# Optimization experiments

Hardware: AMD Instinct MI355X
Metric: run time of the kernel (lower is better)

The kernel has to match this reference:

```python
"""One inference step of a hybrid diffusion / flow-matching backbone (DEPTH layers, shared weights).

Every layer: adaLN-modulated sandwich-RMSNorm sub-layer of parallel head groups
(windowed GQA attention with sink | multi-scale pooling | Conformer conv), all
fed by one combined input projection and merged by one output projection,
then an adaLN-modulated sandwich-RMSNorm squared-ReLU MLP.

Inputs:
  x_prompt (BATCH, SEQ, D_MODEL)           context tokens of new requests (group i)
  x_sample (DEC_BATCH, DEC_SEQ, D_MODEL)   noisy latent tokens, grid rows = DEC_SEQ // GRID_W (group ii)
  cache_k, cache_v (DEC_BATCH, DEPTH, PAST_LEN, N_KV_HEADS, HEAD_DIM)  cached context keys / values
  c (DEC_BATCH, D_MODEL)                   conditioning vectors of the latent requests
  c_ctx (D_MODEL,)                         learned conditioning vector of context tokens
  per-layer weights stacked on a leading DEPTH axis.
Returns (y_prompt, y_sample, new_k, new_v):
  y_prompt (BATCH, SEQ, D_MODEL), y_sample (DEC_BATCH, DEC_SEQ, D_MODEL),
  new_k, new_v (BATCH, DEPTH, SEQ, N_KV_HEADS, HEAD_DIM)  context keys / values per layer.
"""
import jax, jax.numpy as jnp
from jax import lax

D_MODEL = 2048
BATCH = 32
SEQ = 256
DEPTH = 4
DEC_BATCH = 2
DEC_SEQ = 2048
PAST_LEN = 512

GRID_W = 64
HEAD_DIM = 64
ATTN_W = D_MODEL // 2
N_HEADS = ATTN_W // HEAD_DIM
N_KV_HEADS = 4
GQA_GROUP = N_HEADS // N_KV_HEADS
KV_W = N_KV_HEADS * HEAD_DIM
POOL_W = D_MODEL // 4
POOL_WINDOWS = (2, 4, 8, 16)
POOL_GROUPS = len(POOL_WINDOWS)
POOL_GW = POOL_W // POOL_GROUPS
CONV_W = D_MODEL // 4
CONV_K = 31
MIX_W = ATTN_W + POOL_W + CONV_W
IN_W = ATTN_W + 2 * KV_W + POOL_W + 2 * CONV_W
WINDOW = 128
BLOCK = 128
D_FF = 4 * D_MODEL
ROPE_BASE = 10000.0
EPS = 1e-6
NEG = -1e30


def rms_norm(x, g):
    xf = x.astype(jnp.float32)
    y = xf * lax.rsqrt(jnp.mean(xf * xf, axis=-1, keepdims=True) + EPS)
    return (y * g.astype(jnp.float32)).astype(x.dtype)


def layer_norm(x, g, b):
    xf = x.astype(jnp.float32)
    mu = jnp.mean(xf, axis=-1, keepdims=True)
    var = jnp.mean(jnp.square(xf - mu), axis=-1, keepdims=True)
    y = (xf - mu) * lax.rsqrt(var + EPS)
    return (y * g.astype(jnp.float32) + b.astype(jnp.float32)).astype(x.dtype)


def rope_2d(x, rows):
    half = HEAD_DIM // 2
    quarter = half // 2
    inv_freq = 1.0 / (ROPE_BASE ** (jnp.arange(quarter, dtype=jnp.float32) / quarter))
    row_pos = jnp.repeat(jnp.arange(rows, dtype=jnp.float32), GRID_W)
    col_pos = jnp.tile(jnp.arange(GRID_W, dtype=jnp.float32), rows)

    def rotate(u, pos):
        ang = pos[:, None] * inv_freq[None, :]
        cos = jnp.cos(ang)[None, :, None, :]
        sin = jnp.sin(ang)[None, :, None, :]
        u1, u2 = u[..., :quarter], u[..., quarter:]
        return jnp.concatenate([u1 * cos - u2 * sin, u2 * cos + u1 * sin], axis=-1)

    xf = x.astype(jnp.float32)
    out = jnp.concatenate([rotate(xf[..., :half], row_pos), rotate(xf[..., half:], col_pos)], axis=-1)
    return out.astype(x.dtype)


def sink_softmax(s, sink_b):
    sk = jnp.broadcast_to(sink_b.astype(jnp.float32), s.shape[:-1] + (1,))
    return jax.nn.softmax(jnp.concatenate([s, sk], axis=-1), axis=-1)[..., :-1]


def ctx_attention(q, k, v, sink):
    B, S = q.shape[0], q.shape[1]
    qg = q.reshape(B, S, N_KV_HEADS, GQA_GROUP, HEAD_DIM)
    s = jnp.einsum('bqkgd,bpkd->bkgqp', qg, k).astype(jnp.float32) * (HEAD_DIM ** -0.5)
    p = sink_softmax(s, sink.reshape(1, N_KV_HEADS, GQA_GROUP, 1, 1))
    o = jnp.einsum('bkgqp,bpkd->bqkgd', p.astype(v.dtype), v)
    return o.reshape(B, S, ATTN_W)


def latent_attention(q, k, v, ck, cv, sink):
    B, T = q.shape[0], q.shape[1]
    nb = T // BLOCK
    qb = q.reshape(B, nb, BLOCK, N_KV_HEADS, GQA_GROUP, HEAD_DIM)
    pad = ((0, 0), (BLOCK, BLOCK), (0, 0), (0, 0))
    kp = jnp.pad(k, pad).reshape(B, nb + 2, BLOCK, N_KV_HEADS, HEAD_DIM)
    vp = jnp.pad(v, pad).reshape(B, nb + 2, BLOCK, N_KV_HEADS, HEAD_DIM)
    kw = jnp.concatenate([kp[:, :-2], kp[:, 1:-1], kp[:, 2:]], axis=2)
    vw = jnp.concatenate([vp[:, :-2], vp[:, 1:-1], vp[:, 2:]], axis=2)
    qi = jnp.arange(BLOCK)
    kj = jnp.arange(3 * BLOCK)
    bi = jnp.arange(nb)
    rel = kj[None, :] - BLOCK - qi[:, None]
    kpos = bi[:, None] * BLOCK - BLOCK + kj[None, :]
    valid = (jnp.abs(rel) <= WINDOW)[None] & ((kpos >= 0) & (kpos < T))[:, None, :]
    scale = HEAD_DIM ** -0.5
    s_loc = jnp.einsum('bnqkgd,bnskd->bnkgqs', qb, kw).astype(jnp.float32) * scale
    s_loc = jnp.where(valid[None, :, None, None], s_loc, NEG)
    s_ctx = jnp.einsum('bnqkgd,bpkd->bnkgqp', qb, ck).astype(jnp.float32) * scale
    n_loc = 3 * BLOCK
    p = sink_softmax(jnp.concatenate([s_loc, s_ctx], axis=-1),
                     sink.reshape(1, 1, N_KV_HEADS, GQA_GROUP, 1, 1)).astype(v.dtype)
    o = (jnp.einsum('bnkgqs,bnskd->bnqkgd', p[..., :n_loc], vw)
         + jnp.einsum('bnkgqp,bpkd->bnqkgd', p[..., n_loc:], cv))
    return o.reshape(B, T, ATTN_W)


def pool_mixer(u, w_pool, pool_scale):
    B, S = u.shape[0], u.shape[1]
    uf = u.astype(jnp.float32).reshape(B, S, POOL_GROUPS, POOL_GW)
    cs = jnp.concatenate([jnp.zeros((B, 1, POOL_GROUPS, POOL_GW), jnp.float32),
                          lax.cumsum(uf, axis=1)], axis=1)
    t = jnp.arange(S)
    halfw = jnp.array([w // 2 for w in POOL_WINDOWS])
    wins = jnp.array(POOL_WINDOWS)
    lo = jnp.clip(t[:, None] - halfw[None, :], 0, S)
    hi = jnp.clip(t[:, None] - halfw[None, :] + wins[None, :], 0, S)
    gidx = jnp.arange(POOL_GROUPS)[None, :]
    wsum = cs[:, hi, gidx] - cs[:, lo, gidx]
    mean = wsum / (hi - lo).astype(jnp.float32)[None, :, :, None]
    pooled = (mean - uf).astype(u.dtype)
    y = jnp.einsum('bsgc,gcd->bsgd', pooled, w_pool).reshape(B, S, POOL_W)
    return y * pool_scale


def conv_mixer(u, conv_dw, conv_b, ln_g, ln_b, w_pw):
    a, g = jnp.split(u, 2, axis=-1)
    h = a * jax.nn.sigmoid(g)
    h = lax.conv_general_dilated(h, conv_dw[:, None, :], window_strides=(1,),
                                 padding=[(CONV_K // 2, CONV_K // 2)],
                                 dimension_numbers=('NWC', 'WIO', 'NWC'),
                                 feature_group_count=CONV_W) + conv_b
    h = jax.nn.silu(layer_norm(h, ln_g, ln_b))
    return h @ w_pw


def trunk_layer(x, cvec, ctx_kv, lp):
    mods = jnp.split(jax.nn.silu(cvec) @ lp['w_ada'] + lp['b_ada'], 6, axis=-1)
    sh1, sc1, g1, sh2, sc2, g2 = [m[:, None, :] for m in mods]
    B, S = x.shape[0], x.shape[1]
    h = rms_norm(x, lp['g_pre1']) * (1.0 + sc1) + sh1
    z = h @ lp['w_in']
    o1 = ATTN_W
    o2 = o1 + KV_W
    o3 = o2 + KV_W
    o4 = o3 + POOL_W
    q = z[..., :o1].reshape(B, S, N_HEADS, HEAD_DIM)
    k = z[..., o1:o2].reshape(B, S, N_KV_HEADS, HEAD_DIM)
    v = z[..., o2:o3].reshape(B, S, N_KV_HEADS, HEAD_DIM)
    pu = z[..., o3:o4]
    cu = z[..., o4:]
    if ctx_kv is None:
        attn = ctx_attention(q, k, v, lp['sink'])
        kv_out = (k, v)
    else:
        rows = S // GRID_W
        attn = latent_attention(rope_2d(q, rows), rope_2d(k, rows), v, ctx_kv[0], ctx_kv[1], lp['sink'])
        kv_out = None
    pool = pool_mixer(pu, lp['w_pool'], lp['pool_scale'])
    conv = conv_mixer(cu, lp['conv_dw'], lp['conv_b'], lp['conv_ln_g'], lp['conv_ln_b'], lp['w_conv_pw'])
    mix = jnp.concatenate([attn, pool, conv], axis=-1) @ lp['w_out']
    x = x + g1 * rms_norm(mix, lp['g_post1'])
    h = rms_norm(x, lp['g_pre2']) * (1.0 + sc2) + sh2
    f = jnp.square(jax.nn.relu(h @ lp['w_mlp1'])) @ lp['w_mlp2']
    x = x + g2 * rms_norm(f, lp['g_post2'])
    return x, kv_out


def setup_inputs(seed: int = 0) -> dict:
    key = jax.random.key(seed)
    ks = jax.random.split(key, 24)

    def nrm(k, shape, scale):
        return jax.random.normal(k, shape, jnp.float32) * scale

    return {
        'x_prompt': nrm(ks[0], (BATCH, SEQ, D_MODEL), 1.0),
        'x_sample': nrm(ks[1], (DEC_BATCH, DEC_SEQ, D_MODEL), 1.0),
        'cache_k': nrm(ks[2], (DEC_BATCH, DEPTH, PAST_LEN, N_KV_HEADS, HEAD_DIM), 1.0),
        'cache_v': nrm(ks[3], (DEC_BATCH, DEPTH, PAST_LEN, N_KV_HEADS, HEAD_DIM), 1.0),
        'c': nrm(ks[4], (DEC_BATCH, D_MODEL), 1.0),
        'c_ctx': nrm(ks[5], (D_MODEL,), 1.0),
        'w_ada': nrm(ks[6], (DEPTH, D_MODEL, 6 * D_MODEL), D_MODEL ** -0.5),
        'b_ada': nrm(ks[7], (DEPTH, 6 * D_MODEL), 0.02),
        'g_pre1': 1.0 + nrm(ks[8], (DEPTH, D_MODEL), 0.02),
        'g_post1': 1.0 + nrm(ks[9], (DEPTH, D_MODEL), 0.02),
        'g_pre2': 1.0 + nrm(ks[10], (DEPTH, D_MODEL), 0.02),
        'g_post2': 1.0 + nrm(ks[11], (DEPTH, D_MODEL), 0.02),
        'w_in': nrm(ks[12], (DEPTH, D_MODEL, IN_W), D_MODEL ** -0.5),
        'sink': nrm(ks[13], (DEPTH, N_HEADS), 0.5),
        'w_pool': nrm(ks[14], (DEPTH, POOL_GROUPS, POOL_GW, POOL_GW), POOL_GW ** -0.5),
        'pool_scale': 1.0 + nrm(ks[15], (DEPTH, POOL_W), 0.1),
        'conv_dw': nrm(ks[16], (DEPTH, CONV_K, CONV_W), CONV_K ** -0.5),
        'conv_b': nrm(ks[17], (DEPTH, CONV_W), 0.02),
        'conv_ln_g': 1.0 + nrm(ks[18], (DEPTH, CONV_W), 0.02),
        'conv_ln_b': nrm(ks[19], (DEPTH, CONV_W), 0.02),
        'w_conv_pw': nrm(ks[20], (DEPTH, CONV_W, CONV_W), CONV_W ** -0.5),
        'w_out': nrm(ks[21], (DEPTH, MIX_W, D_MODEL), MIX_W ** -0.5),
        'w_mlp1': nrm(ks[22], (DEPTH, D_MODEL, D_FF), D_MODEL ** -0.5),
        'w_mlp2': nrm(ks[23], (DEPTH, D_FF, D_MODEL), D_FF ** -0.5),
    }


def reference(x_prompt, x_sample, cache_k, cache_v, c, c_ctx, w_ada, b_ada, g_pre1, g_post1,
              g_pre2, g_post2, w_in, sink, w_pool, pool_scale, conv_dw, conv_b, conv_ln_g,
              conv_ln_b, w_conv_pw, w_out, w_mlp1, w_mlp2):
    xp = x_prompt
    xs = x_sample
    cvec_ctx = c_ctx[None, :]
    new_ks = []
    new_vs = []
    for l in range(DEPTH):
        lp = {
            'w_ada': w_ada[l], 'b_ada': b_ada[l],
            'g_pre1': g_pre1[l], 'g_post1': g_post1[l], 'g_pre2': g_pre2[l], 'g_post2': g_post2[l],
            'w_in': w_in[l], 'sink': sink[l], 'w_pool': w_pool[l], 'pool_scale': pool_scale[l],
            'conv_dw': conv_dw[l], 'conv_b': conv_b[l], 'conv_ln_g': conv_ln_g[l],
            'conv_ln_b': conv_ln_b[l], 'w_conv_pw': w_conv_pw[l], 'w_out': w_out[l],
            'w_mlp1': w_mlp1[l], 'w_mlp2': w_mlp2[l],
        }
        xp, (k_l, v_l) = trunk_layer(xp, cvec_ctx, None, lp)
        new_ks.append(k_l)
        new_vs.append(v_l)
        xs, _ = trunk_layer(xs, c, (cache_k[:, l], cache_v[:, l]), lp)
    new_k = jnp.stack(new_ks, axis=1)
    new_v = jnp.stack(new_vs, axis=1)
    return (xp, xs, new_k, new_v)
```

## Files before the change

kernel.hip:

```cpp
#include <hip/hip_runtime.h>
#include <cstdio>
#include <cstdint>

namespace pg8 {
#define PG8_LAS __attribute__((address_space(3)))
typedef unsigned short bf16_t;
typedef short bf16x8 __attribute__((ext_vector_type(8)));
typedef float f32x4 __attribute__((ext_vector_type(4)));
typedef unsigned u32x4 __attribute__((ext_vector_type(4)));
constexpr int BM = 256, BK = 64, HALF = 128, HTB = HALF * BK * 2  , STAGE_BYTES = 8 * HTB, NXCD = 8, WGM = 8;

__host__ __device__ __forceinline__ int lds_byte(int r, int c) { const int st = (r >> 4) * 2 + (c >> 5), rr = r & 15, cc = c & 31, ob = rr * 64 + cc * 2; return st * 1024 + (ob ^ (((ob >> 9) & 1) << 5)); }
__host__ __device__ __forceinline__ void stage_rc(int b, int& R, int& C) { const int st = b / 1024, sb = b % 1024, swz = sb ^ (((sb >> 9) & 1) << 5); R = (st >> 1) * 16 + swz / 64; C = (st & 1) * 32 + (swz % 64) / 2; }
__host__ __device__ __forceinline__ int perm32(int rho) { const int n = rho >> 4, i = rho & 15; return 8 * (i >> 2) + 4 * n + (i & 3); }

struct Unit { int pm, pn, kt0, ktn, part; };
struct Gemm { const bf16_t* A; const bf16_t* Bt; int M, N, K; };

struct StaticOrder {
    int nM, nN, nwg, G, c, nt;
    __host__ __device__ void init(int M, int N, int K, int G_, int c_) { nM = M / BM; nN = N / BM; nwg = nM * nN; G = G_; c = c_; nt = K / BK; }
    __host__ __device__ bool next(int i, Unit& u) const {
        const long L = (long)i * G + c; if (L >= nwg) return false;
        int wgid = (int)L; { const int q = nwg / NXCD, r = nwg % NXCD, xcd = wgid % NXCD, off = wgid / NXCD; wgid = (xcd < r ? xcd * (q + 1) : r * (q + 1) + (xcd - r) * q) + off; }
// ... 95 lines not shown
    const size_t tstep = 2 * hstep;
    const unsigned ldsw = (unsigned)wid * 1024u;
    const int aoff = lds_byte(wr * 64 + fr, fq * 8), boff = lds_byte(wc * 32 + fr, fq * 8);
#define PG8_SA(b, h) (((b) * 2 + (h)) * HTB)
#define PG8_SB(b, h) ((4 + (b) * 2 + (h)) * HTB)
#define PG8_STAGE(bufoff, gbase, voff) do { _Pragma("unroll") for (int _i = 0; _i < 2; ++_i) \
        __builtin_amdgcn_global_load_lds((const unsigned*)((const char*)(gbase) + (voff)[_i]), (PG8_LAS unsigned*)(lds + (bufoff) + ldsw + _i * 8192), 16, 0, 0); } while (0)
#define PG8_LDA(dst, b, h) do { _Pragma("unroll") for (int m = 0; m < 4; ++m) _Pragma("unroll") for (int k = 0; k < 2; ++k) dst[m][k] = *(const PG8_LAS bf16x8*)(lds + PG8_SA(b, h) + aoff + m * 2048 + k * 1024); } while (0)
#define PG8_LDB(dst, b, h) do { _Pragma("unroll") for (int n = 0; n < 2; ++n) _Pragma("unroll") for (int k = 0; k < 2; ++k) dst[n][k] = *(const PG8_LAS bf16x8*)(lds + PG8_SB(b, h) + boff + n * 2048 + k * 1024); } while (0)
#define PG8_MMA(ai, bj, At, Bt) do { __builtin_amdgcn_s_setprio(1); _Pragma("unroll") for (int m = 0; m < 4; ++m) _Pragma("unroll") for (int n = 0; n < 2; ++n) _Pragma("unroll") for (int k = 0; k < 2; ++k) \
        acc[ai][bj][m][n] = __builtin_amdgcn_mfma_f32_16x16x32_bf16(Bt[n][k], At[m][k], acc[ai][bj][m][n], 0, 0, 0); __builtin_amdgcn_s_setprio(0); } while (0)
#define PG8_WAIT_V(n) asm volatile("s_waitcnt vmcnt(" #n ")" ::: "memory")
#define PG8_WAIT_L(n) asm volatile("s_waitcnt lgkmcnt(" #n ")" ::: "memory")
#define PG8_BAR __builtin_amdgcn_s_barrier()
#define PG8_SCHED __builtin_amdgcn_sched_barrier(0)
    Unit cur, nxt; int ui = 0;
    if (!S.next(0, cur)) return;
    f32x4 acc[2][2][4][2];
#pragma unroll
    for (int a = 0; a < 2; ++a)
#pragma unroll
        for (int b = 0; b < 2; ++b)
#pragma unroll
            for (int m = 0; m < 4; ++m)
#pragma unroll
                for (int n = 0; n < 2; ++n) acc[a][b][m][n] = (f32x4){0.f, 0.f, 0.f, 0.f};
    bf16x8 At[4][2], B0[2][2], B1[2][2];
    const char* cA = (const char*)g.A + (size_t)cur.pm * tstep + (size_t)cur.kt0 * kstep; const char* cB = (const char*)g.Bt + (size_t)cur.pn * tstep + (size_t)cur.kt0 * kstep;
    S.a_ready(cur);
    if constexpr (SP2) {
        PG8_STAGE(PG8_SB(0, 0), cB, voffB); PG8_STAGE(PG8_SB(0, 1), cB + hstep, voffB); PG8_STAGE(PG8_SA(0, 0), cA, voffA); PG8_STAGE(PG8_SA(0, 1), cA + hstep, voffA);
        if (wr == 1) PG8_BAR;
        PG8_WAIT_V(2); PG8_BAR;
        PG8_STAGE(PG8_SB(1, 0), cB + kstep, voffB); PG8_STAGE(PG8_SA(1, 0), cA + kstep, voffA); PG8_STAGE(PG8_SB(1, 1), cB + hstep + kstep, voffB);
        PG8_WAIT_V(6); PG8_BAR;
    } else {
        PG8_STAGE(PG8_SB(0, 0), cB, voffB); PG8_STAGE(PG8_SA(0, 0), cA, voffA); PG8_STAGE(PG8_SB(0, 1), cB + hstep, voffB); PG8_STAGE(PG8_SA(0, 1), cA + hstep, voffA);
        if (wr == 1) PG8_BAR;
        PG8_WAIT_V(4); PG8_BAR;
        PG8_STAGE(PG8_SB(1, 0), cB + kstep, voffB); PG8_STAGE(PG8_SA(1, 0), cA + kstep, voffA); PG8_STAGE(PG8_SB(1, 1), cB + hstep + kstep, voffB);
        PG8_WAIT_V(6); PG8_BAR;
    }
    for (;;) {
        const bool has_next = S.next(ui + 1, nxt);
        const char* nA = has_next ? (const char*)g.A + (size_t)nxt.pm * tstep + (size_t)nxt.kt0 * kstep : cA; const char* nB = has_next ? (const char*)g.Bt + (size_t)nxt.pn * tstep + (size_t)nxt.kt0 * kstep : cB;
        const int nt = cur.ktn;
        for (int t = 0; t < nt; t += 2) {
            const bool last = (t == nt - 2);
            const char* a1 = cA + (size_t)(t + 1) * kstep;
            const char* a2 = last ? nA : cA + (size_t)(t + 2) * kstep; const char* b2 = last ? nB : cB + (size_t)(t + 2) * kstep;
            const char* a3 = a2 + kstep; const char* b3 = b2 + kstep;
            if (last && has_next) S.a_ready(nxt);
            if constexpr (SP2) {
            PG8_LDB(B0, 0, 0); PG8_LDB(B1, 0, 1); PG8_SCHED; PG8_LDA(At, 0, 0); PG8_STAGE(PG8_SA(1, 1), a1 + hstep, voffA);
            PG8_WAIT_V(8); PG8_WAIT_L(0); PG8_BAR; PG8_MMA(0, 0, At, B0); PG8_MMA(0, 1, At, B1); PG8_BAR; PG8_SCHED;
            PG8_LDA(At, 0, 1); PG8_STAGE(PG8_SB(0, 0), b2, voffB); PG8_STAGE(PG8_SB(0, 1), b2 + hstep, voffB); PG8_STAGE(PG8_SA(0, 0), a2, voffA);
            PG8_WAIT_V(8); PG8_WAIT_L(0); PG8_BAR; PG8_MMA(1, 0, At, B0); PG8_MMA(1, 1, At, B1); PG8_BAR; PG8_SCHED;
            PG8_LDB(B0, 1, 0); PG8_LDB(B1, 1, 1); PG8_SCHED; PG8_LDA(At, 1, 0); PG8_STAGE(PG8_SA(0, 1), a2 + hstep, voffA);
            PG8_WAIT_V(8); PG8_WAIT_L(0); PG8_BAR; PG8_MMA(0, 0, At, B0); PG8_MMA(0, 1, At, B1); PG8_BAR; PG8_SCHED;
            PG8_LDA(At, 1, 1); PG8_STAGE(PG8_SB(1, 0), b3, voffB); PG8_STAGE(PG8_SB(1, 1), b3 + hstep, voffB); PG8_STAGE(PG8_SA(1, 0), a3, voffA);
            PG8_WAIT_V(8); PG8_WAIT_L(0); PG8_BAR; PG8_MMA(1, 0, At, B0); PG8_MMA(1, 1, At, B1); PG8_BAR; PG8_SCHED;
            } else {
            PG8_LDB(B0, 0, 0); PG8_SCHED; PG8_LDA(At, 0, 0); PG8_STAGE(PG8_SA(1, 1), a1 + hstep, voffA);
            PG8_WAIT_L(8); PG8_BAR; PG8_WAIT_L(0); PG8_MMA(0, 0, At, B0); PG8_BAR; PG8_SCHED;
            PG8_LDB(B1, 0, 1); PG8_STAGE(PG8_SB(0, 0), b2, voffB);
            PG8_BAR; PG8_WAIT_L(0); PG8_MMA(0, 1, At, B1); PG8_BAR;
            PG8_LDA(At, 0, 1); PG8_STAGE(PG8_SA(0, 0), a2, voffA);
            PG8_BAR; PG8_WAIT_L(0); PG8_MMA(1, 0, At, B0); PG8_BAR; PG8_SCHED;
            PG8_STAGE(PG8_SB(0, 1), b2 + hstep, voffB);
            PG8_WAIT_V(6); PG8_BAR; PG8_MMA(1, 1, At, B1); PG8_BAR;
            PG8_LDB(B0, 1, 0); PG8_SCHED; PG8_LDA(At, 1, 0); PG8_STAGE(PG8_SA(0, 1), a2 + hstep, voffA);
            PG8_WAIT_L(8); PG8_BAR; PG8_WAIT_L(0); PG8_MMA(0, 0, At, B0); PG8_BAR; PG8_SCHED;
            PG8_LDB(B1, 1, 1); PG8_STAGE(PG8_SB(1, 0), b3, voffB);
            PG8_BAR; PG8_WAIT_L(0); PG8_MMA(0, 1, At, B1); PG8_BAR;
            PG8_LDA(At, 1, 1); PG8_STAGE(PG8_SA(1, 0), a3, voffA);
            PG8_BAR; PG8_WAIT_L(0); PG8_MMA(1, 0, At, B0); PG8_BAR; PG8_SCHED;
            PG8_STAGE(PG8_SB(1, 1), b3 + hstep, voffB);
            PG8_WAIT_V(6); PG8_BAR; PG8_MMA(1, 1, At, B1); PG8_BAR;
            }
        }
        if constexpr (ALIGN_EPI) { if (wr == 0) PG8_BAR; }
        if constexpr (!Epi::AFTER_DRAIN) { E(acc, cur, wr, wc, fr, fq); S.done(cur); }
        if (!has_next) break;
#pragma unroll
        for (int a = 0; a < 2; ++a)
#pragma unroll
            for (int b = 0; b < 2; ++b)
#pragma unroll
                for (int m = 0; m < 4; ++m)
#pragma unroll
                    for (int n = 0; n < 2; ++n) acc[a][b][m][n] = (f32x4){0.f, 0.f, 0.f, 0.f};
        cur = nxt; cA = nA; cB = nB; ++ui;
        if constexpr (ALIGN_EPI) { if (wr == 1) PG8_BAR; }
    }
    PG8_WAIT_V(0);
    if constexpr (!ALIGN_EPI) { if (wr == 0) PG8_BAR; }
    PG8_BAR;
#undef PG8_SA
#undef PG8_SB
#undef PG8_STAGE
#undef PG8_LDA
#undef PG8_LDB
#undef PG8_MMA
#undef PG8_WAIT_V
#undef PG8_WAIT_L
#undef PG8_BAR
#undef PG8_SCHED
}
}

#ifndef PHASE_MASK
#define PHASE_MASK 0xFFFF
#endif
// ... 448 lines not shown
                vf[0][s] = __builtin_shufflevector(a0, a1, 0, 1, 2, 3, 4, 5, 6, 7); vf[1][s] = __builtin_shufflevector(b0, b1, 0, 1, 2, 3, 4, 5, 6, 7);
            }
#pragma unroll
            for (int t = 0; t < 2; ++t) {
                f32x16 X;
                if (LAT) X = XB;
                else {
#pragma unroll
                    for (int i = 0; i < 16; ++i) X[i] = 0.f; }
#pragma unroll
                for (int s = 0; s < 4; ++s) X = MFMA32(kf[s], q[t][s], X);
                float p[16]; float mx = -3.0e38f;
#pragma unroll
                for (int i = 0; i < 16; ++i) { float v = X[i];
                    p[i] = v; mx = fmaxf(mx, v); }
                mx = fmaxf(mx, __shfl_xor(mx, 32));
                const float mrun_old = mrun[t]; const float mnew = fmaxf(mrun_old, mx * C2), alpha = __builtin_amdgcn_exp2f(mrun_old - mnew);
                float rs = 0.f;
#pragma unroll
                for (int i = 0; i < 16; ++i) { p[i] = __builtin_amdgcn_exp2f(fmaf(p[i], C2, -mnew)); rs += p[i]; }
                rs += __shfl_xor(rs, 32);
                lsum[t] = lsum[t] * alpha + rs; mrun[t] = mnew;
                if (__builtin_amdgcn_ballot_w64(mnew != mrun_old) != 0ull) {
#pragma unroll
                    for (int i = 0; i < 16; ++i) { O[t][0][i] *= alpha; O[t][1][i] *= alpha; } }
                v4u p0, p1;
#pragma unroll
                for (int jj = 0; jj < 4; ++jj) { p0[jj] = pk2(p[2 * jj], p[2 * jj + 1]); p1[jj] = pk2(p[8 + 2 * jj], p[9 + 2 * jj]); }
                const bf16x8 pf0 = __builtin_bit_cast(bf16x8, p0), pf1 = __builtin_bit_cast(bf16x8, p1);
                O[t][0] = MFMA32(vf[0][0], pf0, O[t][0]); O[t][1] = MFMA32(vf[1][0], pf0, O[t][1]);
                O[t][0] = MFMA32(vf[0][1], pf1, O[t][0]); O[t][1] = MFMA32(vf[1][1], pf1, O[t][1]);
            }
            if (LAT) { if (dmask) {
#pragma unroll
                for (int i = 0; i < 16; ++i) XB[i] = 0.f; } }
        }
        if (!has_next) break;
        ci = nci;
    }
#undef ATT_DESC
#undef ATT_LOAD
#pragma unroll
    for (int t = 0; t < 2; ++t) {
        const float inv = 1.0f / lsum[t];
        bf16* op = WSB(WS_MIXCAT) + (size_t)(tq + r) * DM + (hq0 + 2 * t) * 64 + 4 * h;
#pragma unroll
        for (int gi = 0; gi < 4; ++gi) {
            v2u o; o.x = pk2(O[t][0][4 * gi] * inv, O[t][0][4 * gi + 1] * inv); o.y = pk2(O[t][0][4 * gi + 2] * inv, O[t][0][4 * gi + 3] * inv); *(v2u*)(op + 8 * gi) = o;
            v2u o2; o2.x = pk2(O[t][1][4 * gi] * inv, O[t][1][4 * gi + 1] * inv); o2.y = pk2(O[t][1][4 * gi + 2] * inv, O[t][1][4 * gi + 3] * inv); *(v2u*)(op + 32 + 8 * gi) = o2;
        }
    }
}

template <int HW> __device__ __forceinline__ void pool_g(const Args& A, const LAS bf16* RAW, int S, int s0, int t0, int c) {
    constexpr int W = 2 * HW; float u[32 + W];
#pragma unroll
    for (int jj = 0; jj < 32 + W; ++jj) u[jj] = bf2f(RAW[(8 - HW + jj) * 512 + c]);
    float sum = 0.f;
#pragma unroll
    for (int jj = 0; jj < W; ++jj) sum += u[jj];
    const bool interior = (s0 >= HW) && (s0 + 31 + HW <= S);
    bf16* op = WSB(WS_MIXCAT) + (size_t)t0 * DM + 1024 + c;
#pragma unroll
    for (int o = 0; o < 32; ++o) {
        float rc = 1.0f / (float)W;
        if (!interior) { const int so = s0 + o; const int lo = so - HW > 0 ? so - HW : 0, hi = so + HW < S ? so + HW : S; rc = __builtin_amdgcn_rcpf((float)(hi - lo)); }
        const float pooled = fmaf(sum, rc, -u[o + HW]);
        const unsigned pk = pk2(pooled, 0.f); op[(size_t)o * DM] = (bf16)(pk & 0xffffu);
        if (o < 31) sum += u[o + W] - u[o]; }
}
__device__ __forceinline__ void convpool_tile(Frame& F, const Args& A, int layer, int ti) {
    asm volatile("" : "+s"(ti));
    const int t0 = ti * 32; int seq0, S;
    if (t0 < MP) { seq0 = t0 & ~(SEQ_P - 1); S = SEQ_P; } else { seq0 = MP + ((t0 - MP) & ~(SEQ_S - 1)); S = SEQ_S; }
    PHASE_IDS(); const int s0 = t0 - seq0, c = tid;
    LAS bf16* RAW = (LAS bf16*)F.lds;
    __syncthreads();
    const bool prompt = t0 < MP;
    v4u st[6], pf[16];
#pragma unroll
    for (int k = 0; k < 6; ++k) { const int i = tid + 512 * k, row = i >> 6, ch8 = (i & 63) * 8, s = s0 - 8 + row, sc = s < 0 ? 0 : (s >= S ? S - 1 : s);
        st[k] = *(const v4u*)(WSB(WS_Z) + (size_t)(seq0 + sc) * INW + OPU + ch8); }
    if (prompt) {
#pragma unroll
        for (int k = 0; k < 16; ++k) { const int i = tid + 512 * k, row = (i >> 7) < 62 ? (i >> 7) : 61, ch8 = (i & 127) * 8, s = s0 - 15 + row, sc = s < 0 ? 0 : (s >= S ? S - 1 : s);
            pf[k] = *(const v4u*)(WSB(WS_Z) + (size_t)(seq0 + sc) * INW + OCA + ch8); }
    } else {
#pragma unroll
        for (int k = 0; k < 4; ++k) { const int i = tid + 512 * k, row = i >> 7, ch8 = (i & 127) * 8, s = s0 - 15 + row, sc = s < 0 ? 0 : (s >= S ? S - 1 : s);
            const bf16* pp = WSB(WS_ZP) + (size_t)(seq0 - MP + sc) * 1024 + ch8;
#pragma unroll
            for (int qk = 0; qk < 4; ++qk) pf[4 * k + qk] = *(const v4u*)(pp + (size_t)qk * MS * 1024); }
    }
#pragma unroll
    for (int k = 0; k < 6; ++k) { const int i = tid + 512 * k, row = i >> 6, ch8 = (i & 63) * 8, s = s0 - 8 + row; v4u v = st[k]; if (s < 0 || s >= S) v = (v4u){0u, 0u, 0u, 0u}; *(LAS v4u*)(RAW + row * 512 + ch8) = v; }
    __syncthreads();
    switch (c >> 7) { case 0: pool_g<1>(A, RAW, S, s0, t0, c); break; case 1: pool_g<2>(A, RAW, S, s0, t0, c); break; case 2: pool_g<4>(A, RAW, S, s0, t0, c); break; default: pool_g<8>(A, RAW, S, s0, t0, c); break; }
    __syncthreads();
    if (prompt) {
#pragma unroll
        for (int k = 0; k < 16; ++k) { const int i = tid + 512 * k, row = i >> 7, ch8 = (i & 127) * 8, s = s0 - 15 + row; v4u v = pf[k]; if (s < 0 || s >= S) v = (v4u){0u, 0u, 0u, 0u}; if (row < 62) *(LAS v4u*)(RAW + row * 1024 + ch8) = v; }
    } else {
#pragma unroll 1
        for (int kb = 0; kb < 4; ++kb) {
            if (kb > 0) {
#pragma unroll
                for (int k = 0; k < 4; ++k) { const int i = tid + 512 * (4 * kb + k), row = (i >> 7) < 62 ? (i >> 7) : 61, ch8 = (i & 127) * 8, s = s0 - 15 + row, sc = s < 0 ? 0 : (s >= S ? S - 1 : s);
                    const bf16* pp = WSB(WS_ZP) + (size_t)(seq0 - MP + sc) * 1024 + ch8;
#pragma unroll
                    for (int qk = 0; qk < 4; ++qk) pf[4 * k + qk] = *(const v4u*)(pp + (size_t)qk * MS * 1024); }
            }
#pragma unroll
            for (int k = 0; k < 4; ++k) { const int i = tid + 512 * (4 * kb + k), row = i >> 7, ch8 = (i & 127) * 8, s = s0 - 15 + row;
                float acc8[8];
#pragma unroll
                for (int e = 0; e < 8; ++e) acc8[e] = 0.f;
#pragma unroll
                for (int qk = 0; qk < 4; ++qk)
#pragma unroll
                    for (int e = 0; e < 4; ++e) { acc8[2 * e] += bflo(pf[4 * k + qk][e]); acc8[2 * e + 1] += bfhi(pf[4 * k + qk][e]); }
                v4u v; v.x = pk2(acc8[0], acc8[1]); v.y = pk2(acc8[2], acc8[3]); v.z = pk2(acc8[4], acc8[5]); v.w = pk2(acc8[6], acc8[7]);
                if (s < 0 || s >= S) v = (v4u){0u, 0u, 0u, 0u};
                if (row < 62) *(LAS v4u*)(RAW + row * 1024 + ch8) = v; }
        }
    }
    float wt[31], hv[62];
#pragma unroll
    for (int j = 0; j < 31; ++j) wt[j] = conv_dw_[((size_t)layer * 31 + j) * 512 + c];
    const float cb = conv_b_[layer * 512 + c];
    __syncthreads();
#pragma unroll
    for (int jj = 0; jj < 62; ++jj) { const float a = bf2f(RAW[jj * 1024 + c]), g = bf2f(RAW[jj * 1024 + 512 + c]); hv[jj] = a * __builtin_amdgcn_rcpf(1.f + __expf(-g)); }
    float acc[32];
#pragma unroll
    for (int o = 0; o < 32; ++o) { float a = cb;
#pragma unroll
        for (int j = 0; j < 31; ++j) a = fmaf(hv[o + j], wt[j], a);
        acc[o] = a; }
    LAS float* CT = (LAS float*)F.lds;
    __syncthreads();
#pragma unroll
    for (int o = 0; o < 32; ++o) CT[o * 512 + c] = acc[o];
    __syncthreads();
    f32x4 lg0 = *(const f32x4*)(conv_ln_g_ + layer * 512 + 8 * lane), lg1 = *(const f32x4*)(conv_ln_g_ + layer * 512 + 8 * lane + 4);
    f32x4 lb0 = *(const f32x4*)(conv_ln_b_ + layer * 512 + 8 * lane), lb1 = *(const f32x4*)(conv_ln_b_ + layer * 512 + 8 * lane + 4);
#pragma unroll 1
    for (int qq = 0; qq < 4; ++qq) {
        const int o = 4 * wv + qq;
        f32x4 v0 = *(const LAS f32x4*)(CT + o * 512 + 8 * lane), v1 = *(const LAS f32x4*)(CT + o * 512 + 8 * lane + 4);
        const float mu = wave_sum((v0[0] + v0[1]) + (v0[2] + v0[3]) + (v1[0] + v1[1]) + (v1[2] + v1[3])) * (1.0f / 512.0f);
        v0 = v0 - mu; v1 = v1 - mu;
        const float var = wave_sum((v0[0] * v0[0] + v0[1] * v0[1]) + (v0[2] * v0[2] + v0[3] * v0[3]) + (v1[0] * v1[0] + v1[1] * v1[1]) + (v1[2] * v1[2] + v1[3] * v1[3])) * (1.0f / 512.0f);
        const float rstd = __builtin_amdgcn_rsqf(var + EPS);
        f32x4 y0 = v0 * rstd * lg0 + lb0, y1 = v1 * rstd * lg1 + lb1;
#pragma unroll
        for (int e = 0; e < 4; ++e) { y0[e] = y0[e] * __builtin_amdgcn_rcpf(1.f + __expf(-y0[e])); y1[e] = y1[e] * __builtin_amdgcn_rcpf(1.f + __expf(-y1[e])); }
        v4u ov; ov.x = pk2(y0[0], y0[1]); ov.y = pk2(y0[2], y0[3]); ov.z = pk2(y1[0], y1[1]); ov.w = pk2(y1[2], y1[3]);
        *(v4u*)(WSB(WS_MIXCAT) + (size_t)(t0 + o) * DM + 1536 + 8 * lane) = ov;
    }
}

__global__ void __launch_bounds__(NWAVES * 64, 2) fwd_kernel(Args args) {
    extern __shared__ __attribute__((aligned(16))) unsigned char lds[];
    Frame F;
    F.lds = (LAS unsigned char*)lds;
    F.G = gridDim.x; F.bx = blockIdx.x;
    const Args& A = args;
    unsigned char* ws = args.ws;
    volatile LAS unsigned* MISC = (volatile LAS unsigned*)(F.lds + MISC_OFF);
    if (threadIdx.x < 32) MISC[threadIdx.x] = 0u;
    __syncthreads();
    XcdBarrier bar = xcd_barrier_post((unsigned*)(ws + WS_CTL) + CW_BAR, MISC + 8);

    for (int rep = 0; rep < DUPN(0); ++rep) { if (PH(0)) p0a(F, A);
    xcd_barrier(bar); }
    for (int rp_ = 0; rp_ < DUPN(1); ++rp_) {
        const int fl = F.bx >> 5, fu = F.bx & 31;
        pg8::OneUnit S; S.has = F.bx < 128; S.pm = fu >> 2; S.pn = fu & 3;
        S.kt0 = (S.pn == 0) ? 0 : (S.pn == 1 ? 4 : 8); S.nt = (S.pn < 2) ? 4 : 8;
        const int fls = S.has ? fl : 0;
        pg8::Gemm g{WSB(WS_WOT2) + (size_t)fls * DM * 1024, WSB(WS_WBD) + (size_t)fls * 1024 * 1024, DM, 1024, 1024};
        pg8::EpiB<0, false> E{WSB(WS_WOUT) + (size_t)fls * DM * DM + 1024, DM, nullptr, nullptr, 0, nullptr, 0, 0, 0};
        if (PH(1)) pg8::gemm_phase<pg8::EpiB<0, false>, pg8::OneUnit, false, true>(F.lds, g, S, E);
        __syncthreads();
        const int gt = F.bx * (NWAVES * 64) + (int)threadIdx.x, NGT = F.G * NWAVES * 64;
        if (PH(2)) thin_phase<0, false>(F, A, nullptr, 0, 0, g_pre1_, DM, 0, 0, true);
    }
    xcd_barrier(bar);

    for (int l = 0; l < DEPTH; ++l) {
        for (int rep = 0; rep < DUPN(3); ++rep) {
            pg8::Gemm g{WSB(WS_H), WSB(WS_WIN) + (size_t)l * INW * DM, M, INW, DM}; pg8::P1Order S; S.c = F.bx; S.nt = DM / 64;
            pg8::EpiB<0, true> E{WSB(WS_Z), INW, A.out + OUT_NK, A.out + OUT_NV, l, WSB(WS_ZP), 1024, (size_t)MS * 1024, 2048};
            if (PH(3)) pg8::gemm_phase<pg8::EpiB<0, true>, pg8::P1Order, true, true>(F.lds, g, S, E);
        xcd_barrier(bar);
        }
        for (int rep = 0; rep < DUPN(4); ++rep) {
            if (F.bx < 128) { if (PH(4)) { attn_unit<true>(F, A, l, F.bx); __syncthreads(); } if (PH(6)) { convpool_tile(F, A, l, F.bx); __syncthreads(); } }
            else { if (PH(5)) { attn_unit<false>(F, A, l, 2 * (F.bx - 128)); __syncthreads(); attn_unit<false>(F, A, l, 2 * (F.bx - 128) + 1); __syncthreads(); }
                   if (PH(6)) { convpool_tile(F, A, l, F.bx); __syncthreads(); convpool_tile(F, A, l, 128 + F.bx); __syncthreads(); } }
        xcd_barrier(bar);
        }
        for (int rep = 0; rep < DUPN(7); ++rep) {
            pg8::Gemm g{WSB(WS_MIXCAT), WSB(WS_WOUT) + (size_t)l * DM * DM, M, DM, DM}; pg8::SplitOrder S; S.c = F.bx; S.nt = DM / 64;
            pg8::EpiB<0, false> E{WSB(WS_MIX), DM, nullptr, nullptr, 0, WSB(WS_MIX2), DM, 0, 0};
            if (PH(7)) pg8::gemm_phase<pg8::EpiB<0, false>, pg8::SplitOrder, true, true>(F.lds, g, S, E);
            if (rep + 1 < DUPN(7)) xcd_barrier(bar);
        }
        thin_phase<1, false, 4>(F, A, g_post1_ + l * DM, 2 * DM, l, g_pre2_ + l * DM, 4 * DM, 3 * DM, l, l == 0, &bar);
        xcd_barrier(bar);
        for (int rep = 0; rep < DUPN(9); ++rep) {
            pg8::Gemm g{WSB(WS_H), WSB(WS_W1) + (size_t)l * DFF * DM, M, DFF, DM}; pg8::StaticOrder S; S.init(M, DFF, DM, F.G, F.bx);
            pg8::EpiB<1, false> E{WSB(WS_U), DFF, nullptr, nullptr, 0, nullptr, 0, 0, 0};
            if (PH(9)) pg8::gemm_phase<pg8::EpiB<1, false>, pg8::StaticOrder, true, true>(F.lds, g, S, E);
        xcd_barrier(bar);
        }
        for (int rep = 0; rep < DUPN(10); ++rep) {
            pg8::Gemm g{WSB(WS_U), WSB(WS_W2) + (size_t)l * DM * DFF, M, DM, DFF}; pg8::SplitOrder S; S.c = F.bx; S.nt = DFF / 64;
            pg8::EpiB<0, false> E{WSB(WS_MIX), DM, nullptr, nullptr, 0, WSB(WS_MIX2), DM, 0, 0};
            if (PH(10)) pg8::gemm_phase<pg8::EpiB<0, false>, pg8::SplitOrder, true, true>(F.lds, g, S, E);
            if (rep + 1 < DUPN(10)) xcd_barrier(bar);
        }
        if (l + 1 < DEPTH) { thin_phase<1, false, 4>(F, A, g_post2_ + l * DM, 5 * DM, l, g_pre1_ + (l + 1) * DM, DM, 0, l + 1, false, &bar); xcd_barrier(bar); }
        else thin_phase<2, false, 4>(F, A, g_post2_ + l * DM, 5 * DM, l, nullptr, 0, 0, l, false, &bar);
    }
}

extern "C" void kernel_launch(void* const* d_in, const int* in_sizes, int n_in, void* d_out, int out_size, void* d_ws, size_t ws_size, hipStream_t stream) {
    static int grid = 0;
    if (grid == 0) {
        if (n_in != 24 || ws_size < WS_END) { fprintf(stderr, "kernel_launch: bad arguments (n_in %d, ws %zu)\n", n_in, ws_size); grid = -1; return; }
        int dev = 0, cus = 0, per_cu = 0;
        if (hipGetDevice(&dev) != hipSuccess || hipDeviceGetAttribute(&cus, hipDeviceAttributeMultiprocessorCount, dev) != hipSuccess) { grid = -1; return; }
        if (hipFuncSetAttribute((const void*)fwd_kernel, hipFuncAttributeMaxDynamicSharedMemorySize, LDS_BYTES) != hipSuccess) { fprintf(stderr, "kernel_launch: hipFuncSetAttribute failed\n"); grid = -1; return; }
        if (hipOccupancyMaxActiveBlocksPerMultiprocessor(&per_cu, (const void*)fwd_kernel, NWAVES * 64, LDS_BYTES) != hipSuccess || per_cu < 1) { fprintf(stderr, "kernel_launch: occupancy query says %d\n", per_cu); per_cu = 1; }
        (void)hipGetLastError();
        if (cus < 256) { fprintf(stderr, "kernel_launch: needs 256 CUs, found %d\n", cus); grid = -1; return; }
        grid = 256;
    }
    if (grid < 0) return;
    (void)in_sizes; (void)out_size;
    if (hipMemsetAsync((char*)d_ws + WS_CTL, 0, CTL_ZERO_BYTES, stream) != hipSuccess) return;
    Args a{};
    for (int i = 0; i < 24; ++i) a.in[i] = (const float*)d_in[i];
    a.out = (float*)d_out; a.ws = (unsigned char*)d_ws;
    hipLaunchKernelGGL(fwd_kernel, dim3(grid), dim3(NWAVES * 64), LDS_BYTES, stream, a);
}
```

Before: 4.736 ms.

## Fuse context attention pairs per block and prefetch next conv-pool tile inputs

Adds attn_ctx_pair, which handles one (batch, kv-head) pair per block. It loads both 128-key K/V chunks into LDS once and processes both query halves against them, replacing two separate attn_unit calls. Both this function and convpool_tile now prefetch the next conv-pool tile's input rows into registers while the current work runs, hiding that global load latency. The SP2 GEMM inner loop is also reordered to issue the global-to-LDS stage copies before the LDS fragment reads. The cost is higher register pressure from the prefetch buffer and a more complex attention path.

```diff
diff --git a/kernel.hip b/kernel.hip
--- a/kernel.hip
+++ b/kernel.hip
@@ -171,13 +171,13 @@
             const char* a3 = a2 + kstep; const char* b3 = b2 + kstep;
             if (last && has_next) S.a_ready(nxt);
             if constexpr (SP2) {
-            PG8_LDB(B0, 0, 0); PG8_LDB(B1, 0, 1); PG8_SCHED; PG8_LDA(At, 0, 0); PG8_STAGE(PG8_SA(1, 1), a1 + hstep, voffA);
+            PG8_STAGE(PG8_SA(1, 1), a1 + hstep, voffA); PG8_SCHED; PG8_LDB(B0, 0, 0); PG8_LDB(B1, 0, 1); PG8_SCHED; PG8_LDA(At, 0, 0);
             PG8_WAIT_V(8); PG8_WAIT_L(0); PG8_BAR; PG8_MMA(0, 0, At, B0); PG8_MMA(0, 1, At, B1); PG8_BAR; PG8_SCHED;
-            PG8_LDA(At, 0, 1); PG8_STAGE(PG8_SB(0, 0), b2, voffB); PG8_STAGE(PG8_SB(0, 1), b2 + hstep, voffB); PG8_STAGE(PG8_SA(0, 0), a2, voffA);
+            PG8_STAGE(PG8_SB(0, 0), b2, voffB); PG8_STAGE(PG8_SB(0, 1), b2 + hstep, voffB); PG8_STAGE(PG8_SA(0, 0), a2, voffA); PG8_SCHED; PG8_LDA(At, 0, 1);
             PG8_WAIT_V(8); PG8_WAIT_L(0); PG8_BAR; PG8_MMA(1, 0, At, B0); PG8_MMA(1, 1, At, B1); PG8_BAR; PG8_SCHED;
-            PG8_LDB(B0, 1, 0); PG8_LDB(B1, 1, 1); PG8_SCHED; PG8_LDA(At, 1, 0); PG8_STAGE(PG8_SA(0, 1), a2 + hstep, voffA);
+            PG8_STAGE(PG8_SA(0, 1), a2 + hstep, voffA); PG8_SCHED; PG8_LDB(B0, 1, 0); PG8_LDB(B1, 1, 1); PG8_SCHED; PG8_LDA(At, 1, 0);
             PG8_WAIT_V(8); PG8_WAIT_L(0); PG8_BAR; PG8_MMA(0, 0, At, B0); PG8_MMA(0, 1, At, B1); PG8_BAR; PG8_SCHED;
-            PG8_LDA(At, 1, 1); PG8_STAGE(PG8_SB(1, 0), b3, voffB); PG8_STAGE(PG8_SB(1, 1), b3 + hstep, voffB); PG8_STAGE(PG8_SA(1, 0), a3, voffA);
+            PG8_STAGE(PG8_SB(1, 0), b3, voffB); PG8_STAGE(PG8_SB(1, 1), b3 + hstep, voffB); PG8_STAGE(PG8_SA(1, 0), a3, voffA); PG8_SCHED; PG8_LDA(At, 1, 1);
             PG8_WAIT_V(8); PG8_WAIT_L(0); PG8_BAR; PG8_MMA(1, 0, At, B0); PG8_MMA(1, 1, At, B1); PG8_BAR; PG8_SCHED;
             } else {
             PG8_LDB(B0, 0, 0); PG8_SCHED; PG8_LDA(At, 0, 0); PG8_STAGE(PG8_SA(1, 1), a1 + hstep, voffA);
@@ -732,6 +732,115 @@
     }
 }
 
+__device__ __forceinline__ void attn_ctx_pair(Frame& F, const Args& A, int layer, int pair, v4u (&pre)[6], int next_ti) {
+    asm volatile("" : "+s"(pair));
+    PHASE_IDS(); const int w = wv, r = lane & 31, h = lane >> 5;
+    const int kvh = pair & 3, b = pair >> 2;
+    const int hq0 = kvh * 4 + (w >> 2);
+    constexpr int IMG = 36864;
+    const int skey = tid >> 2, spr = tid & 3, sc0 = (spr >> 1) * 32 + (spr & 1) * 8, vkey = (w & 1) * 64 + lane, vc = w >> 1;
+    const float sk0 = sink_[layer * 16 + hq0], sk1 = sink_[layer * 16 + hq0 + 2];
+    v4u qn[2][4];
+#define CTX_QLOAD(half_) do { const int tq_ = b * SEQ_P + (half_) * 128 + 32 * (w & 3); _Pragma("unroll") for (int t = 0; t < 2; ++t) { const bf16* qp = WSB(WS_Z) + (size_t)(tq_ + r) * INW + (hq0 + 2 * t) * 64 + 8 * h; \
+        _Pragma("unroll") for (int s = 0; s < 4; ++s) qn[t][s] = *(const v4u*)(qp + 16 * s); } } while (0)
+    {
+        v4u ka[2], kb2[2], va[2], vb2[2];
+#pragma unroll
+        for (int c = 0; c < 2; ++c) { const size_t row0 = (size_t)b * SEQ_P + (size_t)c * 128;
+            const bf16* ksrc = WSB(WS_Z) + (row0 + skey) * INW + OK_ + kvh * 64 + sc0; ka[c] = *(const v4u*)ksrc; kb2[c] = *(const v4u*)(ksrc + 16);
+            const bf16* vsrc = WSB(WS_Z) + (row0 + vkey) * INW + OV_ + kvh * 64; va[c] = *(const v4u*)(vsrc + 8 * vc); vb2[c] = *(const v4u*)(vsrc + 8 * (vc + 4)); }
+        CTX_QLOAD(0);
+        __syncthreads();
+#pragma unroll
+        for (int c = 0; c < 2; ++c) { LAS bf16* Ks = (LAS bf16*)(F.lds + c * IMG); LAS bf16* Vt = Ks + 128 * KS_LD;
+            *(LAS v4u*)(Ks + skey * KS_LD + sc0) = ka[c]; *(LAS v4u*)(Ks + skey * KS_LD + sc0 + 16) = kb2[c];
+#pragma unroll
+            for (int e = 0; e < 4; ++e) { Vt[(8 * vc + 2 * e) * VT_LD + vkey] = (bf16)(va[c][e] & 0xffffu); Vt[(8 * vc + 2 * e + 1) * VT_LD + vkey] = (bf16)(va[c][e] >> 16);
+                Vt[(8 * (vc + 4) + 2 * e) * VT_LD + vkey] = (bf16)(vb2[c][e] & 0xffffu); Vt[(8 * (vc + 4) + 2 * e + 1) * VT_LD + vkey] = (bf16)(vb2[c][e] >> 16); } }
+    }
+    __syncthreads();
+    constexpr float C2 = 0.125f * LOG2E;
+#pragma unroll 1
+    for (int half = 0; half < 2; ++half) {
+        const int tq = b * SEQ_P + half * 128 + 32 * (w & 3);
+        bf16x8 q[2][4];
+#pragma unroll
+        for (int t = 0; t < 2; ++t)
+#pragma unroll
+            for (int s = 0; s < 4; ++s) q[t][s] = __builtin_bit_cast(bf16x8, qn[t][s]);
+        if (half == 0) CTX_QLOAD(1);
+        else if (next_ti >= 0) {
+            const int nt0 = next_ti * 32; int nseq0, nS;
+            if (nt0 < MP) { nseq0 = nt0 & ~(SEQ_P - 1); nS = SEQ_P; } else { nseq0 = MP + ((nt0 - MP) & ~(SEQ_S - 1)); nS = SEQ_S; }
+            const int ns0 = nt0 - nseq0;
+#pragma unroll
+            for (int k = 0; k < 6; ++k) { const int i = tid + 512 * k, row = i >> 6, ch8 = (i & 63) * 8, s = ns0 - 8 + row, sc = s < 0 ? 0 : (s >= nS ? nS - 1 : s);
+                pre[k] = *(const v4u*)(WSB(WS_Z) + (size_t)(nseq0 + sc) * INW + OPU + ch8); }
+        }
+        f32x16 O[2][2];
+#pragma unroll
+        for (int t = 0; t < 2; ++t)
+#pragma unroll
+            for (int i = 0; i < 16; ++i) { O[t][0][i] = 0.f; O[t][1][i] = 0.f; }
+        float mrun[2], lsum[2];
+#pragma unroll
+        for (int t = 0; t < 2; ++t) { mrun[t] = (t ? sk1 : sk0) * LOG2E; lsum[t] = 1.0f; }
+#pragma unroll 1
+        for (int kt8 = 0; kt8 < 8; ++kt8) {
+            const int c = kt8 >> 2, kt = kt8 & 3;
+            const LAS bf16* Ks = (const LAS bf16*)(F.lds + c * IMG); const LAS bf16* Vt = Ks + 128 * KS_LD;
+            bf16x8 kf[4];
+#pragma unroll
+            for (int s = 0; s < 4; ++s) kf[s] = *(const LAS bf16x8*)(Ks + (32 * kt + r) * KS_LD + 16 * s + 8 * h);
+            bf16x8 vf[2][2];
+#pragma unroll
+            for (int s = 0; s < 2; ++s) {
+                const LAS bf16* v0p = Vt + r * VT_LD + 32 * kt + 16 * s + 4 * h; const LAS bf16* v1p = v0p + 32 * VT_LD;
+                const s16x4 a0 = *(const LAS s16x4*)v0p, a1 = *(const LAS s16x4*)(v0p + 8), b0 = *(const LAS s16x4*)v1p, b1 = *(const LAS s16x4*)(v1p + 8);
+                vf[0][s] = __builtin_shufflevector(a0, a1, 0, 1, 2, 3, 4, 5, 6, 7); vf[1][s] = __builtin_shufflevector(b0, b1, 0, 1, 2, 3, 4, 5, 6, 7);
+            }
+#pragma unroll
+            for (int t = 0; t < 2; ++t) {
+                f32x16 X;
+#pragma unroll
+                for (int i = 0; i < 16; ++i) X[i] = 0.f;
+#pragma unroll
+                for (int s = 0; s < 4; ++s) X = MFMA32(kf[s], q[t][s], X);
+                float p[16]; float mx = -3.0e38f;
+#pragma unroll
+                for (int i = 0; i < 16; ++i) { p[i] = X[i]; mx = fmaxf(mx, X[i]); }
+                mx = fmaxf(mx, __shfl_xor(mx, 32));
+                const float mrun_old = mrun[t]; const float mnew = fmaxf(mrun_old, mx * C2), alpha = __builtin_amdgcn_exp2f(mrun_old - mnew);
+                float rs = 0.f;
+#pragma unroll
+                for (int i = 0; i < 16; ++i) { p[i] = __builtin_amdgcn_exp2f(fmaf(p[i], C2, -mnew)); rs += p[i]; }
+                rs += __shfl_xor(rs, 32);
+                lsum[t] = lsum[t] * alpha + rs; mrun[t] = mnew;
+                if (__builtin_amdgcn_ballot_w64(mnew != mrun_old) != 0ull) {
+#pragma unroll
+                    for (int i = 0; i < 16; ++i) { O[t][0][i] *= alpha; O[t][1][i] *= alpha; } }
+                v4u p0, p1;
+#pragma unroll
+                for (int jj = 0; jj < 4; ++jj) { p0[jj] = pk2(p[2 * jj], p[2 * jj + 1]); p1[jj] = pk2(p[8 + 2 * jj], p[9 + 2 * jj]); }
+                const bf16x8 pf0 = __builtin_bit_cast(bf16x8, p0), pf1 = __builtin_bit_cast(bf16x8, p1);
+                O[t][0] = MFMA32(vf[0][0], pf0, O[t][0]); O[t][1] = MFMA32(vf[1][0], pf0, O[t][1]);
+                O[t][0] = MFMA32(vf[0][1], pf1, O[t][0]); O[t][1] = MFMA32(vf[1][1], pf1, O[t][1]);
+            }
+        }
+#pragma unroll
+        for (int t = 0; t < 2; ++t) {
+            const float inv = 1.0f / lsum[t];
+            bf16* op = WSB(WS_MIXCAT) + (size_t)(tq + r) * DM + (hq0 + 2 * t) * 64 + 4 * h;
+#pragma unroll
+            for (int gi = 0; gi < 4; ++gi) {
+                v2u o; o.x = pk2(O[t][0][4 * gi] * inv, O[t][0][4 * gi + 1] * inv); o.y = pk2(O[t][0][4 * gi + 2] * inv, O[t][0][4 * gi + 3] * inv); *(v2u*)(op + 8 * gi) = o;
+                v2u o2; o2.x = pk2(O[t][1][4 * gi] * inv, O[t][1][4 * gi + 1] * inv); o2.y = pk2(O[t][1][4 * gi + 2] * inv, O[t][1][4 * gi + 3] * inv); *(v2u*)(op + 32 + 8 * gi) = o2;
+            }
+        }
+    }
+#undef CTX_QLOAD
+}
+
 template <int HW> __device__ __forceinline__ void pool_g(const Args& A, const LAS bf16* RAW, int S, int s0, int t0, int c) {
     constexpr int W = 2 * HW; float u[32 + W];
 #pragma unroll
@@ -749,18 +858,30 @@
         const unsigned pk = pk2(pooled, 0.f); op[(size_t)o * DM] = (bf16)(pk & 0xffffu);
         if (o < 31) sum += u[o + W] - u[o]; }
 }
-__device__ __forceinline__ void convpool_tile(Frame& F, const Args& A, int layer, int ti) {
+__device__ __forceinline__ void convpool_tile(Frame& F, const Args& A, int layer, int ti, v4u (&pre)[6], bool have_pre, int next_ti) {
     asm volatile("" : "+s"(ti));
     const int t0 = ti * 32; int seq0, S;
     if (t0 < MP) { seq0 = t0 & ~(SEQ_P - 1); S = SEQ_P; } else { seq0 = MP + ((t0 - MP) & ~(SEQ_S - 1)); S = SEQ_S; }
     PHASE_IDS(); const int s0 = t0 - seq0, c = tid;
     LAS bf16* RAW = (LAS bf16*)F.lds;
     __syncthreads();
+    {
+        v4u st[6];
+        if (have_pre) {
+#pragma unroll
+            for (int k = 0; k < 6; ++k) st[k] = pre[k];
+        } else {
+#pragma unroll
+            for (int k = 0; k < 6; ++k) { const int i = tid + 512 * k, row = i >> 6, ch8 = (i & 63) * 8, s = s0 - 8 + row, sc = s < 0 ? 0 : (s >= S ? S - 1 : s);
+                st[k] = *(const v4u*)(WSB(WS_Z) + (size_t)(seq0 + sc) * INW + OPU + ch8); }
+        }
+#pragma unroll
+        for (int k = 0; k < 6; ++k) { const int i = tid + 512 * k, row = i >> 6, s = s0 - 8 + row; if (s < 0 || s >= S) st[k] = (v4u){0u, 0u, 0u, 0u}; }
+#pragma unroll
+        for (int k = 0; k < 6; ++k) { const int i = tid + 512 * k, row = i >> 6, ch8 = (i & 63) * 8; *(LAS v4u*)(RAW + row * 512 + ch8) = st[k]; }
+    }
     const bool prompt = t0 < MP;
-    v4u st[6], pf[16];
-#pragma unroll
-    for (int k = 0; k < 6; ++k) { const int i = tid + 512 * k, row = i >> 6, ch8 = (i & 63) * 8, s = s0 - 8 + row, sc = s < 0 ? 0 : (s >= S ? S - 1 : s);
-        st[k] = *(const v4u*)(WSB(WS_Z) + (size_t)(seq0 + sc) * INW + OPU + ch8); }
+    v4u pf[16];
     if (prompt) {
 #pragma unroll
         for (int k = 0; k < 16; ++k) { const int i = tid + 512 * k, row = (i >> 7) < 62 ? (i >> 7) : 61, ch8 = (i & 127) * 8, s = s0 - 15 + row, sc = s < 0 ? 0 : (s >= S ? S - 1 : s);
@@ -772,8 +893,6 @@
 #pragma unroll
             for (int qk = 0; qk < 4; ++qk) pf[4 * k + qk] = *(const v4u*)(pp + (size_t)qk * MS * 1024); }
     }
-#pragma unroll
-    for (int k = 0; k < 6; ++k) { const int i = tid + 512 * k, row = i >> 6, ch8 = (i & 63) * 8, s = s0 - 8 + row; v4u v = st[k]; if (s < 0 || s >= S) v = (v4u){0u, 0u, 0u, 0u}; *(LAS v4u*)(RAW + row * 512 + ch8) = v; }
     __syncthreads();
     switch (c >> 7) { case 0: pool_g<1>(A, RAW, S, s0, t0, c); break; case 1: pool_g<2>(A, RAW, S, s0, t0, c); break; case 2: pool_g<4>(A, RAW, S, s0, t0, c); break; default: pool_g<8>(A, RAW, S, s0, t0, c); break; }
     __syncthreads();
@@ -822,6 +941,14 @@
 #pragma unroll
     for (int o = 0; o < 32; ++o) CT[o * 512 + c] = acc[o];
     __syncthreads();
+    if (next_ti >= 0) {
+        const int nt0 = next_ti * 32; int nseq0, nS;
+        if (nt0 < MP) { nseq0 = nt0 & ~(SEQ_P - 1); nS = SEQ_P; } else { nseq0 = MP + ((nt0 - MP) & ~(SEQ_S - 1)); nS = SEQ_S; }
+        const int ns0 = nt0 - nseq0;
+#pragma unroll
+        for (int k = 0; k < 6; ++k) { const int i = tid + 512 * k, row = i >> 6, ch8 = (i & 63) * 8, s = ns0 - 8 + row, sc = s < 0 ? 0 : (s >= nS ? nS - 1 : s);
+            pre[k] = *(const v4u*)(WSB(WS_Z) + (size_t)(nseq0 + sc) * INW + OPU + ch8); }
+    }
     f32x4 lg0 = *(const f32x4*)(conv_ln_g_ + layer * 512 + 8 * lane), lg1 = *(const f32x4*)(conv_ln_g_ + layer * 512 + 8 * lane + 4);
     f32x4 lb0 = *(const f32x4*)(conv_ln_b_ + layer * 512 + 8 * lane), lb1 = *(const f32x4*)(conv_ln_b_ + layer * 512 + 8 * lane + 4);
 #pragma unroll 1
@@ -876,9 +1003,14 @@
         xcd_barrier(bar);
         }
         for (int rep = 0; rep < DUPN(4); ++rep) {
-            if (F.bx < 128) { if (PH(4)) { attn_unit<true>(F, A, l, F.bx); __syncthreads(); } if (PH(6)) { convpool_tile(F, A, l, F.bx); __syncthreads(); } }
-            else { if (PH(5)) { attn_unit<false>(F, A, l, 2 * (F.bx - 128)); __syncthreads(); attn_unit<false>(F, A, l, 2 * (F.bx - 128) + 1); __syncthreads(); }
-                   if (PH(6)) { convpool_tile(F, A, l, F.bx); __syncthreads(); convpool_tile(F, A, l, 128 + F.bx); __syncthreads(); } }
+            v4u pre[6];
+#pragma unroll
+            for (int k = 0; k < 6; ++k) pre[k] = (v4u){0u, 0u, 0u, 0u};
+            if (F.bx < 128) { if (PH(4)) { attn_unit<true>(F, A, l, F.bx); __syncthreads(); } }
+            else if (PH(5)) { attn_ctx_pair(F, A, l, F.bx - 128, pre, F.bx); __syncthreads(); }
+            if (PH(6)) { const int ntile = F.bx < 128 ? 1 : 2;
+#pragma unroll 1
+                for (int k = 0; k < ntile; ++k) { convpool_tile(F, A, l, F.bx + 128 * k, pre, k > 0 || F.bx >= 128, (k + 1 < ntile) ? F.bx + 128 * (k + 1) : -1); __syncthreads(); } }
         xcd_barrier(bar);
         }
         for (int rep = 0; rep < DUPN(7); ++rep) {
```

Measured after the change: 4.705 ms, median of 3. About the same (-0.7%).
